# Optimization experiments

Measured on AMD Instinct MI355X. Metric: run time of the kernel, lower is better.

## Reference

```python
import math
import jax, jax.numpy as jnp
from jax import lax

D_MODEL = 1024
BATCH = 4
SEQ = 4096
DEPTH = 2

GRID_W = 64
CTX_LEN = 256
N_EVEN = (DEPTH + 1) // 2
N_ODD = DEPTH // 2
N_MOD = 6

N_Q_HEADS = 8
N_KV_HEADS = 2
Q_PER_KV = N_Q_HEADS // N_KV_HEADS
HEAD_DIM = 64
ATTN_WIDTH = N_Q_HEADS * HEAD_DIM
KV_WIDTH = N_KV_HEADS * HEAD_DIM
FOURIER_GROUPS = 8
FOURIER_GROUP_W = 64
FOURIER_WIDTH = FOURIER_GROUPS * FOURIER_GROUP_W
KV_START = FOURIER_WIDTH + ATTN_WIDTH
MIX_IN_WIDTH = KV_START + 2 * KV_WIDTH
MIX_OUT_WIDTH = FOURIER_WIDTH + ATTN_WIDTH
WINDOW = 128
BLOCK = 128
ATTN_SCALE = HEAD_DIM ** -0.5
ROPE_BASE = 10000.0
NEG_INF = -1e30

SSM_GROUP_W = 16
SSM_GROUPS = D_MODEL // SSM_GROUP_W
SSM_STATE = 64
DT_MIN = 0.001
DT_MAX = 0.1

FFN_MULT = 256
FFN_HIDDEN = -(-8 * D_MODEL // (3 * FFN_MULT)) * FFN_MULT
RMS_EPS = 1e-6


def rms_norm(x, g):
    x32 = x.astype(jnp.float32)
    y = x32 * lax.rsqrt(jnp.mean(x32 * x32, axis=-1, keepdims=True) + RMS_EPS)
    return (y * g.astype(jnp.float32)).astype(x.dtype)


def adaln(cond, w, b):
    return jnp.split(jax.nn.silu(cond) @ w + b, N_MOD, axis=-1)


def swiglu(h, w_gate, w_up, w_down):
    return (jax.nn.silu(h @ w_gate) * (h @ w_up)) @ w_down


def axial_rope(rows):
    t_row = jnp.repeat(jnp.arange(rows, dtype=jnp.float32), GRID_W)
    t_col = jnp.tile(jnp.arange(GRID_W, dtype=jnp.float32), rows)
    n_freq = HEAD_DIM // 4
    inv_freq = ROPE_BASE ** (-jnp.arange(n_freq, dtype=jnp.float32) / n_freq)
    ang = jnp.concatenate([t_row[:, None] * inv_freq, t_col[:, None] * inv_freq], axis=-1)
    return jnp.cos(ang), jnp.sin(ang)


def apply_rope(x, cos, sin):
    x32 = x.astype(jnp.float32)
    x1, x2 = x32[..., 0::2], x32[..., 1::2]
    cs, sn = cos[None, :, None, :], sin[None, :, None, :]
    out = jnp.stack([x1 * cs - x2 * sn, x1 * sn + x2 * cs], axis=-1).reshape(x.shape)
    return out.astype(x.dtype)


def fourier_mix(f):
    bn, t, _ = f.shape
    g = f.astype(jnp.float32).reshape(bn, t, FOURIER_GROUPS, FOURIER_GROUP_W)
    y = jnp.fft.fft2(g, axes=(1, 3), norm='ortho').real
    return y.reshape(bn, t, FOURIER_WIDTH).astype(f.dtype)


def sink_column(sink, lead_shape):
    s = sink.astype(jnp.float32).reshape(N_KV_HEADS, Q_PER_KV, 1, 1)
    return jnp.broadcast_to(s, lead_shape + (1,))


def window_attention(q, k, v, kc, vc, sink):
    bn, n_tok = q.shape[:2]
    n_ctx = kc.shape[1]
    nb = n_tok // BLOCK
    qb = q.reshape(bn, nb, BLOCK, N_KV_HEADS, Q_PER_KV, HEAD_DIM)

    def bands(t):
        tp = jnp.pad(t, ((0, 0), (BLOCK, BLOCK), (0, 0), (0, 0)))
        tp = tp.reshape(bn, nb + 2, BLOCK, N_KV_HEADS, HEAD_DIM)
        return jnp.concatenate([tp[:, :-2], tp[:, 1:-1], tp[:, 2:]], axis=2)

    kw, vw = bands(k), bands(v)
    s_win = jnp.einsum('bnqhgd,bnkhd->bnhgqk', qb, kw).astype(jnp.float32) * ATTN_SCALE
    s_ctx = jnp.einsum('bnqhgd,bchd->bnhgqc', qb, kc).astype(jnp.float32) * ATTN_SCALE
    qi = jnp.arange(BLOCK)[:, None]
    kj = jnp.arange(3 * BLOCK)[None, :]
    in_win = jnp.abs(kj - BLOCK - qi) <= WINDOW
    kpos = jnp.arange(nb)[:, None] * BLOCK + kj - BLOCK
    valid = in_win[None] & ((kpos >= 0) & (kpos < n_tok))[:, None, :]
    s_win = jnp.where(valid[None, :, None, None], s_win, NEG_INF)
    logits = jnp.concatenate([sink_column(sink, s_ctx.shape[:-1]), s_ctx, s_win], axis=-1)
    p = jax.nn.softmax(logits, axis=-1)
    p_ctx = p[..., 1:1 + n_ctx].astype(v.dtype)
    p_win = p[..., 1 + n_ctx:].astype(v.dtype)
    o = (jnp.einsum('bnhgqc,bchd->bnqhgd', p_ctx, vc)
         + jnp.einsum('bnhgqk,bnkhd->bnqhgd', p_win, vw))
    return o.reshape(bn, n_tok, ATTN_WIDTH)


def context_attention(qc, kc, vc, sink):
    bn, n_ctx = qc.shape[:2]
    q = qc.reshape(bn, n_ctx, N_KV_HEADS, Q_PER_KV, HEAD_DIM)
    s = jnp.einsum('bqhgd,bkhd->bhgqk', q, kc).astype(jnp.float32) * ATTN_SCALE
    p = jax.nn.softmax(jnp.concatenate([sink_column(sink, s.shape[:-1]), s], axis=-1), axis=-1)
    o = jnp.einsum('bhgqk,bkhd->bqhgd', p[..., 1:].astype(vc.dtype), vc)
    return o.reshape(bn, n_ctx, ATTN_WIDTH)


def fourier_attention_mix(h_lat, h_ctx, w_in, w_out, sink, cos, sin, with_ctx_out):
    bn, n_tok, _ = h_lat.shape
    n_ctx = h_ctx.shape[1]
    p = h_lat @ w_in
    f = p[..., :FOURIER_WIDTH]
    q = p[..., FOURIER_WIDTH:KV_START].reshape(bn, n_tok, N_Q_HEADS, HEAD_DIM)
    k = p[..., KV_START:KV_START + KV_WIDTH].reshape(bn, n_tok, N_KV_HEADS, HEAD_DIM)
    v = p[..., KV_START + KV_WIDTH:].reshape(bn, n_tok, N_KV_HEADS, HEAD_DIM)
    kvc = h_ctx @ w_in[:, KV_START:]
    kc = kvc[..., :KV_WIDTH].reshape(bn, n_ctx, N_KV_HEADS, HEAD_DIM)
    vc = kvc[..., KV_WIDTH:].reshape(bn, n_ctx, N_KV_HEADS, HEAD_DIM)
    q, k = apply_rope(q, cos, sin), apply_rope(k, cos, sin)
    o_lat = jnp.concatenate([fourier_mix(f), window_attention(q, k, v, kc, vc, sink)], axis=-1) @ w_out
    o_ctx = None
    if with_ctx_out:
        pc = h_ctx @ w_in[:, :KV_START]
        qc = pc[..., FOURIER_WIDTH:].reshape(bn, n_ctx, N_Q_HEADS, HEAD_DIM)
        o_ctx = jnp.concatenate([fourier_mix(pc[..., :FOURIER_WIDTH]),
                                 context_attention(qc, kc, vc, sink)], axis=-1) @ w_out
    return o_lat, o_ctx


def s5_discretize(a_re, a_im, log_dt, b_re, b_im):
    a_re, a_im = a_re.astype(jnp.float32), a_im.astype(jnp.float32)
    b_re, b_im = b_re.astype(jnp.float32), b_im.astype(jnp.float32)
    dt = jnp.exp(log_dt.astype(jnp.float32))[:, None]
    mag = jnp.exp(a_re * dt)
    abar_re, abar_im = mag * jnp.cos(a_im * dt), mag * jnp.sin(a_im * dt)
    nr, ni = abar_re - 1.0, abar_im
    den = a_re * a_re + a_im * a_im
    f_re = (nr * a_re + ni * a_im) / den
    f_im = (ni * a_re - nr * a_im) / den
    bbar_re = f_re[..., None] * b_re - f_im[..., None] * b_im
    bbar_im = f_re[..., None] * b_im + f_im[..., None] * b_re
    return abar_re, abar_im, bbar_re, bbar_im


def complex_scan(abar_re, abar_im, bu_re, bu_im, h0):
    if h0 is not None:
        h0_re, h0_im = h0
        bu_re = bu_re.at[0].add(abar_re * h0_re - abar_im * h0_im)
        bu_im = bu_im.at[0].add(abar_re * h0_im + abar_im * h0_re)
    n_t = bu_re.shape[0]
    a_re = jnp.broadcast_to(abar_re, (n_t, 1) + abar_re.shape)
    a_im = jnp.broadcast_to(abar_im, (n_t, 1) + abar_im.shape)

    def combine(e1, e2):
        ar1, ai1, br1, bi1 = e1
        ar2, ai2, br2, bi2 = e2
        return (ar1 * ar2 - ai1 * ai2, ar1 * ai2 + ai1 * ar2,
                ar2 * br1 - ai2 * bi1 + br2, ar2 * bi1 + ai2 * br1 + bi2)

    _, _, h_re, h_im = lax.associative_scan(combine, (a_re, a_im, bu_re, bu_im), axis=0)
    return h_re, h_im


def s5_drive(bbar_re, bbar_im, u):
    return (jnp.einsum('gph,tbgh->tbgp', bbar_re, u), jnp.einsum('gph,tbgh->tbgp', bbar_im, u))


def s5_readout(c_re, c_im, h_re, h_im):
    return jnp.einsum('ghp,tbgp->tbgh', c_re, h_re) - jnp.einsum('ghp,tbgp->tbgh', c_im, h_im)


def s5_glu(y, like, glu_w):
    n_t, bn = y.shape[:2]
    y = y.reshape(n_t, bn, D_MODEL).transpose(1, 0, 2).astype(like.dtype)
    a, g = jnp.split(jax.nn.gelu(y) @ glu_w, 2, axis=-1)
    return a * jax.nn.sigmoid(g)


def s5_mix(h_lat, h_ctx, a_re, a_im, log_dt, b_re, b_im, c_re, c_im, d_skip, glu_w, with_ctx_out):
    bn = h_lat.shape[0]

    def time_major(t):
        return t.astype(jnp.float32).transpose(1, 0, 2).reshape(t.shape[1], bn, SSM_GROUPS, SSM_GROUP_W)

    u_lat, u_ctx = time_major(h_lat), time_major(h_ctx)
    d_g = d_skip.astype(jnp.float32).reshape(SSM_GROUPS, SSM_GROUP_W)
    y_lat = d_g * u_lat
    y_ctx = d_g * u_ctx if with_ctx_out else None
    for direction in range(2):
        abar_re, abar_im, bbar_re, bbar_im = s5_discretize(
            a_re[direction], a_im[direction], log_dt[direction], b_re[direction], b_im[direction])
        cr, ci = c_re[direction].astype(jnp.float32), c_im[direction].astype(jnp.float32)
        seq_ctx = u_ctx if direction == 0 else u_ctx[::-1]
        seq_lat = u_lat if direction == 0 else u_lat[::-1]
        hc_re, hc_im = complex_scan(abar_re, abar_im, *s5_drive(bbar_re, bbar_im, seq_ctx), None)
        hl_re, hl_im = complex_scan(abar_re, abar_im, *s5_drive(bbar_re, bbar_im, seq_lat),
                                    (hc_re[-1], hc_im[-1]))
        yl = s5_readout(cr, ci, hl_re, hl_im)
        y_lat = y_lat + (yl if direction == 0 else yl[::-1])
        if with_ctx_out:
            yc = s5_readout(cr, ci, hc_re, hc_im)
            y_ctx = y_ctx + (yc if direction == 0 else yc[::-1])
    o_lat = s5_glu(y_lat, h_lat, glu_w)
    o_ctx = s5_glu(y_ctx, h_ctx, glu_w) if with_ctx_out else None
    return o_lat, o_ctx


def setup_inputs(seed: int = 0) -> dict:
    key = jax.random.key(seed)
    ks = jax.random.split(key, 23)
    f32 = jnp.float32
    D, F, G, P, H = D_MODEL, FFN_HIDDEN, SSM_GROUPS, SSM_STATE, SSM_GROUP_W

    def nrm(k, shape, std):
        return std * jax.random.normal(k, shape, f32)

    return {
        'x': nrm(ks[0], (BATCH, SEQ, D), 1.0),
        'c': nrm(ks[1], (BATCH, D), 1.0),
        'ctx': nrm(ks[2], (BATCH, CTX_LEN, D), 1.0),
        'c_ctx': nrm(ks[3], (D,), 1.0),
        'mod_w': nrm(ks[4], (DEPTH, D, N_MOD * D), 0.5 * D ** -0.5),
        'mod_b': nrm(ks[5], (DEPTH, N_MOD * D), 0.02),
        'norm_g': 1.0 + nrm(ks[6], (DEPTH, 2, D), 0.02),
        'ffn_w_gate': nrm(ks[7], (DEPTH, D, F), D ** -0.5),
        'ffn_w_up': nrm(ks[8], (DEPTH, D, F), D ** -0.5),
        'ffn_w_down': nrm(ks[9], (DEPTH, F, D), F ** -0.5),
        'mix_w_in': nrm(ks[10], (N_EVEN, D, MIX_IN_WIDTH), D ** -0.5),
        'mix_w_out': nrm(ks[11], (N_EVEN, MIX_OUT_WIDTH, D), MIX_OUT_WIDTH ** -0.5),
        'attn_sink': nrm(ks[12], (N_EVEN, N_Q_HEADS), 0.5),
        'ssm_a_re': -0.5 + nrm(ks[13], (N_ODD, 2, G, P), 0.01),
        'ssm_a_im': jnp.pi * jnp.arange(P, dtype=f32) + nrm(ks[14], (N_ODD, 2, G, P), 0.01),
        'ssm_log_dt': jax.random.uniform(ks[15], (N_ODD, 2, G), f32, math.log(DT_MIN), math.log(DT_MAX)),
        'ssm_b_re': nrm(ks[16], (N_ODD, 2, G, P, H), (2 * H) ** -0.5),
        'ssm_b_im': nrm(ks[17], (N_ODD, 2, G, P, H), (2 * H) ** -0.5),
        'ssm_c_re': nrm(ks[18], (N_ODD, 2, G, H, P), 0.5),
        'ssm_c_im': nrm(ks[19], (N_ODD, 2, G, H, P), 0.5),
# ... rest of the reference not shown
```

## Files before the change

kernel.hip:

```cpp
#include <hip/hip_runtime.h>
#include <hip/hip_cooperative_groups.h>
#include <cstdio>
namespace cg = cooperative_groups;

#define LAS __attribute__((address_space(3)))
typedef unsigned short bf16_t;
typedef short bf16x8 __attribute__((ext_vector_type(8)));
typedef float f32x4 __attribute__((ext_vector_type(4)));
typedef float f32x16 __attribute__((ext_vector_type(16)));
typedef unsigned u32x4 __attribute__((ext_vector_type(4)));
typedef unsigned u32x2 __attribute__((ext_vector_type(2)));

constexpr int NT = 512;
constexpr int DM_ = 1024, SEQ_ = 4096, NB_ = 4, CTXL = 256, FF = 2816;
constexpr int NLAT = NB_ * SEQ_;
constexpr int NCTX = NB_ * CTXL;
constexpr int NTOK = NLAT + NCTX;
constexpr int GROWS = 1088;
constexpr int SROWS = 1280;

constexpr size_t MiB = 1u << 20;
constexpr size_t O_WINA = 0;
constexpr size_t O_WINB = O_WINA + 1280ull * 1024 * 2;
constexpr size_t O_WOUT = O_WINB + 768ull * 1024 * 2;
// ... 401 lines not shown
                const float rinv = S[ai * 128 + wr * 64 + m * 16 + fr];
#pragma unroll
                for (int bj = 0; bj < 2; ++bj)
#pragma unroll
                    for (int n = 0; n < 2; ++n) *(f32x4*)(op + (size_t)(ai * 128 + m * 16) * 1024 + bj * 128 + 4 * n) = acc[ai][bj][m][n] * rinv * fv[bj][n];
            }
    }
};
struct EpiResNorm {
    static constexpr bool AFTER_DRAIN = true;
    const float* X; float* H; const float* gate; const float* ng; const float* mods_l; bf16_t* XNo; float* xss; unsigned* pcnt; unsigned* tmo;
    __device__ __forceinline__ void fused(Acc& acc, const Unit& u, int wr, int wc, int fr, int fq, LAS unsigned char* lds, int wid, int lane) const {
        LAS float* P = (LAS float*)lds; LAS float* S = (LAS float*)(lds + 8192);
        const int row0 = u.arow + wr * 64 + fr, col0 = u.brow + wc * 32 + fq * 8, b = row0 >> 12;
        const float* ip = X + (size_t)row0 * 1024 + col0; float* op = H + (size_t)row0 * 1024 + col0;
        {
            const float* gp = gate + b * 6144 + col0; f32x4 gv[2][2];
#pragma unroll
            for (int bj = 0; bj < 2; ++bj)
#pragma unroll
                for (int n = 0; n < 2; ++n) gv[bj][n] = *(const f32x4*)(gp + bj * 128 + 4 * n);
#pragma unroll
            for (int ai = 0; ai < 2; ++ai)
#pragma unroll
                for (int m = 0; m < 4; ++m) {
                    float s = 0.f;
#pragma unroll
                    for (int bj = 0; bj < 2; ++bj)
#pragma unroll
                        for (int n = 0; n < 2; ++n) {
                            const f32x4 hv = *(const f32x4*)(ip + (size_t)(ai * 128 + m * 16) * 1024 + bj * 128 + 4 * n);
                            const f32x4 h = hv + gv[bj][n] * acc[ai][bj][m][n]; acc[ai][bj][m][n] = h;
                            *(f32x4*)(op + (size_t)(ai * 128 + m * 16) * 1024 + bj * 128 + 4 * n) = h;
                            s += (h[0] * h[0] + h[1] * h[1]) + (h[2] * h[2] + h[3] * h[3]);
                        }
                    s += __shfl_xor(s, 16); s += __shfl_xor(s, 32);
                    if (fq == 0) P[(ai * 128 + wr * 64 + m * 16 + fr) * 4 + wc] = s;
                }
        }
        asm volatile("s_waitcnt lgkmcnt(0)" ::: "memory"); __builtin_amdgcn_s_barrier(); asm volatile("" ::: "memory");
        const int row = wid * 32 + (lane & 31);
        if (lane < 32) {
            const float t = (P[row * 4 + 0] + P[row * 4 + 1]) + (P[row * 4 + 2] + P[row * 4 + 3]);
            __hip_atomic_store((unsigned*)xss + ((size_t)(u.arow + row) * 4 + u.pn), __float_as_uint(t), __ATOMIC_RELAXED, __HIP_MEMORY_SCOPE_AGENT);
        }
        asm volatile("s_waitcnt vmcnt(0)" ::: "memory");
        if (lane == 0) __hip_atomic_fetch_add(pcnt + 64 * u.pm, 1u, __ATOMIC_RELAXED, __HIP_MEMORY_SCOPE_AGENT);
        if (wid == 0) {
            unsigned sp = 0;
            while ((unsigned)__builtin_amdgcn_readfirstlane(__hip_atomic_load(pcnt + 64 * u.pm, __ATOMIC_RELAXED, __HIP_MEMORY_SCOPE_AGENT)) < 32u) {
                __builtin_amdgcn_s_sleep(2);
                if ((++sp & 1023u) == 0u) { if (__hip_atomic_load(tmo, __ATOMIC_RELAXED, __HIP_MEMORY_SCOPE_AGENT) != 0u) break; if (sp > (1u << 22)) { if (lane == 0) atomicAdd(tmo, 1u); break; } }
            }
            __builtin_amdgcn_fence(__ATOMIC_ACQUIRE, "agent");
        }
        asm volatile("s_waitcnt vmcnt(0) lgkmcnt(0)" ::: "memory"); __builtin_amdgcn_s_barrier(); asm volatile("" ::: "memory");
        if (lane < 32) {
            const unsigned* slot = (const unsigned*)xss + (size_t)(u.arow + row) * 4; float t = 0.f;
#pragma unroll
            for (int q = 0; q < 4; ++q) t += __uint_as_float(__hip_atomic_load(slot + q, __ATOMIC_RELAXED, __HIP_MEMORY_SCOPE_AGENT));
            S[row] = rsqrtf(t * (1.0f / 1024.0f) + 1e-6f);
        }
        asm volatile("s_waitcnt lgkmcnt(0)" ::: "memory"); __builtin_amdgcn_s_barrier(); asm volatile("" ::: "memory");
        bf16_t* xp = XNo + (size_t)row0 * 1024 + col0;
#pragma unroll
        for (int bj = 0; bj < 2; ++bj) {
            f32x4 mv[2], sv[2];
#pragma unroll
            for (int n = 0; n < 2; ++n) { const int c = col0 + bj * 128 + 4 * n; const f32x4 g4 = *(const f32x4*)(ng + c), s4 = *(const f32x4*)(mods_l + (size_t)b * 6144 + 4 * 1024 + c); sv[n] = *(const f32x4*)(mods_l + (size_t)b * 6144 + 3 * 1024 + c);
#pragma unroll
                for (int j = 0; j < 4; ++j) mv[n][j] = g4[j] * (1.0f + s4[j]); }
#pragma unroll
            for (int ai = 0; ai < 2; ++ai)
#pragma unroll
                for (int m = 0; m < 4; ++m) {
                    const float rinv = S[ai * 128 + wr * 64 + m * 16 + fr];
                    const f32x4 y0 = acc[ai][bj][m][0] * rinv * mv[0] + sv[0], y1 = acc[ai][bj][m][1] * rinv * mv[1] + sv[1];
                    *(u32x4*)(xp + (size_t)(ai * 128 + m * 16) * 1024 + bj * 128) = pack8(y0, y1);
                }
        }
    }
};
struct EpiPart {
    float* slab;
    __device__ __forceinline__ void operator()(const Acc& acc, const Unit& u, int wr, int wc, int fr, int fq) const {
        float* base = slab + (size_t)(u.kofs >> 8) * 1024 * 1024;
#pragma unroll
        for (int ai = 0; ai < 2; ++ai)
#pragma unroll
            for (int m = 0; m < 4; ++m) {
                const int row = u.arow + ai * 128 + wr * 64 + m * 16 + fr;
                float* op = base + (size_t)row * 1024;
#pragma unroll
                for (int bj = 0; bj < 2; ++bj) {
                    const int col = u.brow + bj * 128 + wc * 32 + fq * 8;
                    *(f32x4*)(op + col) = acc[ai][bj][m][0]; *(f32x4*)(op + col + 4) = acc[ai][bj][m][1];
                }
            }
    }
};
struct EpiSwiglu {
    bf16_t* ACT;
    __device__ __forceinline__ void operator()(const Acc& acc, const Unit& u, int wr, int wc, int fr, int fq) const {
#pragma unroll
        for (int ai = 0; ai < 2; ++ai)
#pragma unroll
            for (int m = 0; m < 4; ++m) {
                const int row = u.arow + ai * 128 + wr * 64 + m * 16 + fr;
                const int col = u.pn * 128 + wc * 32 + fq * 8;
                f32x4 o0, o1;
#pragma unroll
                for (int j = 0; j < 4; ++j) { o0[j] = siluf_(acc[ai][0][m][0][j]) * acc[ai][1][m][0][j]; o1[j] = siluf_(acc[ai][0][m][1][j]) * acc[ai][1][m][1][j]; }
                *(u32x4*)(ACT + (size_t)row * FF + col) = pack8(o0, o1);
            }
    }
};
struct EpiGlu {
    float* H; const float* gate;
    __device__ __forceinline__ void operator()(const Acc& acc, const Unit& u, int wr, int wc, int fr, int fq) const {
        const int b = u.arow >> 12; const int col = u.pn * 128 + wc * 32 + fq * 8;
        const float* gp = gate + b * 6144 + col;
        float* hp0 = H + (size_t)(u.arow + wr * 64 + fr) * 1024 + col;
        f32x4 gv[2];
#pragma unroll
        for (int n = 0; n < 2; ++n) gv[n] = *(const f32x4*)(gp + 4 * n);
#pragma unroll
        for (int ai = 0; ai < 2; ++ai) {
            f32x4 hv[4][2];
#pragma unroll
            for (int m = 0; m < 4; ++m)
#pragma unroll
                for (int n = 0; n < 2; ++n) hv[m][n] = *(const f32x4*)(hp0 + (size_t)(ai * 128 + m * 16) * 1024 + 4 * n);
#pragma unroll
            for (int m = 0; m < 4; ++m)
#pragma unroll
                for (int n = 0; n < 2; ++n) {
                    f32x4 o;
#pragma unroll
                    for (int j = 0; j < 4; ++j) o[j] = hv[m][n][j] + gv[n][j] * (acc[ai][0][m][n][j] * sigmoidf_(acc[ai][1][m][n][j]));
                    *(f32x4*)(hp0 + (size_t)(ai * 128 + m * 16) * 1024 + 4 * n) = o;
                }
        }
    }
};
struct EpiGluNorm {
    static constexpr bool AFTER_DRAIN = true;
    float* H; const float* gate; const float* ng; const float* mods_l; bf16_t* XNo; float* xss; unsigned* pcnt; unsigned* tmo;
    __device__ __forceinline__ void fused(Acc& acc, const Unit& u, int wr, int wc, int fr, int fq, LAS unsigned char* lds, int wid, int lane) const {
        LAS float* P = (LAS float*)lds; LAS float* S = (LAS float*)(lds + 8192);
        const int row0 = u.arow + wr * 64 + fr, col = u.pn * 128 + wc * 32 + fq * 8, b = row0 >> 12;
        float* hp = H + (size_t)row0 * 1024 + col;
        {
            const float* gp = gate + b * 6144 + col; f32x4 gv[2];
#pragma unroll
            for (int n = 0; n < 2; ++n) gv[n] = *(const f32x4*)(gp + 4 * n);
#pragma unroll
            for (int ai = 0; ai < 2; ++ai)
#pragma unroll
                for (int m = 0; m < 4; ++m) {
                    float s = 0.f;
#pragma unroll
                    for (int n = 0; n < 2; ++n) {
                        const f32x4 hv = *(const f32x4*)(hp + (size_t)(ai * 128 + m * 16) * 1024 + 4 * n); f32x4 o;
#pragma unroll
                        for (int j = 0; j < 4; ++j) o[j] = hv[j] + gv[n][j] * (acc[ai][0][m][n][j] * sigmoidf_(acc[ai][1][m][n][j]));
                        *(f32x4*)(hp + (size_t)(ai * 128 + m * 16) * 1024 + 4 * n) = o; acc[ai][0][m][n] = o;
                        s += (o[0] * o[0] + o[1] * o[1]) + (o[2] * o[2] + o[3] * o[3]);
                    }
                    s += __shfl_xor(s, 16); s += __shfl_xor(s, 32);
                    if (fq == 0) P[(ai * 128 + wr * 64 + m * 16 + fr) * 4 + wc] = s;
                }
        }
        asm volatile("s_waitcnt lgkmcnt(0)" ::: "memory"); __builtin_amdgcn_s_barrier(); asm volatile("" ::: "memory");
        const int row = wid * 32 + (lane & 31);
        if (lane < 32) {
            const float t = (P[row * 4 + 0] + P[row * 4 + 1]) + (P[row * 4 + 2] + P[row * 4 + 3]);
            __hip_atomic_store((unsigned*)xss + ((size_t)(u.arow + row) * 8 + u.pn), __float_as_uint(t), __ATOMIC_RELAXED, __HIP_MEMORY_SCOPE_AGENT);
        }
        asm volatile("s_waitcnt vmcnt(0)" ::: "memory");
        if (lane == 0) __hip_atomic_fetch_add(pcnt + 64 * u.pm, 1u, __ATOMIC_RELAXED, __HIP_MEMORY_SCOPE_AGENT);
// ... 221 lines not shown
        WinA[(size_t)(512 + grp * 64 + n) * 1024 + kt * 64 + kk] = f2bf(as);
    }
    __syncthreads();
}

__device__ __forceinline__ void p0_dft_item(const Params& p, int it, LAS float* L) {
    const int tid = otid();
    __syncthreads();
    for (int i = tid; i < 256; i += NT) L[i] = cospif((float)i / 128.0f);
    __syncthreads();
    if (it == 0) {
        bf16_t* D = (bf16_t*)(p.ws + O_D256);
        for (int idx = tid; idx < 512 * 512; idx += NT) {
            const int row = idx >> 9, col = idx & 511; const int ro = row >> 8, k = row & 255, cs = col >> 8, t = col & 255; const int ph = (k * t) & 255;
            const float C = L[ph], S = L[(ph - 64) & 255];
            const float v = ro == 0 ? (cs == 0 ? C : -S) : (cs == 0 ? -S : -C);
            D[idx] = f2bf(v);
        }
    } else {
        bf16_t* Dc = (bf16_t*)(p.ws + O_DC);
        for (int idx = tid; idx < 256 * 512; idx += NT) {
            const int k = idx >> 9, j = idx & 511, t = j & 255, cs = j >> 8; const int ph = (k * t) & 255;
            Dc[idx] = f2bf((cs ? -L[(ph - 64) & 255] : L[ph]) * (1.0f / 128.0f));
        }
    }
    __syncthreads();
}

constexpr int P0_S5 = 64, P0_ADA = 192, P0_FOLD = 128, P0_TR = 134, P0_DFT = 2, P0_MISC = 1;
constexpr int P0_ITEMS = P0_S5 + P0_ADA + P0_FOLD + P0_TR + P0_DFT + P0_MISC;

__device__ __forceinline__ void p0_transpose_dispatch(const Params& p, int it, LAS float* L) {
    unsigned char* ws = p.ws;
    const float* src; int ld, K, c0; bf16_t* dst; float scale = 1.0f;
    if (it < 16) { const int l = it >> 3; it &= 7; src = p.ffn_d + (size_t)l * FF * 1024; ld = 1024; K = FF; c0 = 128 * it; dst = (bf16_t*)(ws + (l ? O_WD1 : O_WD0)) + (size_t)(128 * it) * FF; }
    else {
        it -= 16;
        if (it < 4) { src = p.w_in; ld = 1280; K = 1024; c0 = 512 + 128 * it; dst = (bf16_t*)(ws + O_WINB) + (size_t)(128 * it) * 1024; scale = 0.125f * 1.4426950408889634f; }
        else if (it < 5) { src = p.w_in; ld = 1280; K = 1024; c0 = 1024; dst = (bf16_t*)(ws + O_WINB) + (size_t)512 * 1024; }
        else if (it < 6) { src = p.w_in; ld = 1280; K = 1024; c0 = 1152; dst = (bf16_t*)(ws + O_WINB) + (size_t)640 * 1024; }
        else if (it < 14) { it -= 6; src = p.w_out; ld = 1024; K = 1024; c0 = 128 * it; dst = (bf16_t*)(ws + O_WOUT) + (size_t)(128 * it) * 1024; }
        else if (it < 14 + 88) {
            it -= 14; const int l = it / 44; it -= l * 44;
            bf16_t* wgu = (bf16_t*)(ws + (l ? O_WGU1 : O_WGU0));
            const int up = it / 22, tile = it % 22;
            src = (up ? p.ffn_u : p.ffn_g) + (size_t)l * 1024 * FF; ld = FF; K = 1024; c0 = 128 * tile; dst = wgu + (size_t)(tile * 256 + up * 128) * 1024;
        } else {
            it -= 102; c0 = 128 * it; const int half = c0 >> 10, j = c0 & 1023;
            src = p.glu_w; ld = 2048; K = 1024; dst = (bf16_t*)(ws + O_GLU) + (size_t)((j >> 7) * 256 + half * 128) * 1024;
        }
    }
    p0_transpose(src, ld, K, c0, dst, scale, L);
}

__device__ __forceinline__ void p0_misc(const Params& p) {
    const int tid = otid();
    float* rc = (float*)(p.ws + O_ROPE); float* rs = rc + 1024;
    for (int i = tid; i < 1024; i += NT) { const int pp = i >> 4, f = i & 15; const float inv = powf(10000.0f, -(float)f / 16.0f); const float ang = (float)pp * inv; float s, c; sincosf(ang, &s, &c); rc[i] = c; rs[i] = s; }
}

__device__ __forceinline__ void p0_dispatch(const Params& p, int it, LAS float* L) {
    int i = it;
    if (i < 64) { p0_s5_item(p, i, L); return; } i -= 64;
    if (i < 16) { p0_transpose_dispatch(p, i, L); return; } i -= 16;
    if (i < 128) { p0_fold_item(p, i, L); return; } i -= 128;
    if (i < 118) { p0_transpose_dispatch(p, 16 + i, L); return; } i -= 118;
    if (i < 192) { p0_adaln_item(p, i, L); return; } i -= 192;
    if (i < 2) { p0_dft_item(p, i, L); return; } i -= 2;
    p0_misc(p);
}
__device__ __forceinline__ void phase_p0(const Params& p, LAS float* L, unsigned* qhead, volatile LAS unsigned* qslot) {
    for (;;) {
        __syncthreads();
        if (threadIdx.x == 0) qslot[0] = __hip_atomic_fetch_add(qhead, 1u, __ATOMIC_RELAXED, __HIP_MEMORY_SCOPE_AGENT);
        __syncthreads();
        const int it = (int)qslot[0];
        if (it >= P0_ITEMS) break;
        p0_dispatch(p, it, L);
    }
}

template <int MODE>
__device__ __forceinline__ void phase_norm(const float* src_lat, const float* src_ctx, int nrows, const float* ng, const float* mods_l, int sh_idx, int sc_idx, bf16_t* dstb, float* dstf,
                                           const float* part = nullptr, int npart = 0, const float* pgate = nullptr, float* hstore = nullptr, int row_first = 0) {
    const int tid_ = otid(); const int lane = tid_ & 63, wv = obid() * 8 + (tid_ >> 6), nw = gridDim.x * 8;
    for (int row = row_first + wv; row < nrows; row += nw) {
        const float* sp; int mr;
        if (row < NLAT) { sp = src_lat + (size_t)row * 1024; mr = row >> 12; } else { sp = src_ctx + (size_t)(row - NLAT) * 1024; mr = 4; }
        f32x4 v[4]; float ss = 0.f;
#pragma unroll
        for (int i = 0; i < 4; ++i) v[i] = *(const f32x4*)(sp + i * 256 + lane * 4);
        if (npart > 0 && row >= NLAT) {
#pragma unroll
            for (int i = 0; i < 4; ++i) {
                const int col = i * 256 + lane * 4; f32x4 s = {0.f, 0.f, 0.f, 0.f};
#pragma unroll 2
                for (int k = 0; k < npart; ++k) s += *(const f32x4*)(part + ((size_t)k * 1024 + (row - NLAT)) * 1024 + col);
                v[i] += *(const f32x4*)(pgate + col) * s;
                if (hstore) *(f32x4*)(hstore + (size_t)(row - NLAT) * 1024 + col) = v[i];
            }
        }
#pragma unroll
        for (int i = 0; i < 4; ++i) ss += v[i][0] * v[i][0] + v[i][1] * v[i][1] + v[i][2] * v[i][2] + v[i][3] * v[i][3];
#pragma unroll
        for (int o = 32; o >= 1; o >>= 1) ss += __shfl_xor(ss, o);
        const float rinv = rsqrtf(ss * (1.0f / 1024.0f) + 1e-6f);
#pragma unroll
        for (int i = 0; i < 4; ++i) {
            const int col = i * 256 + lane * 4; const f32x4 gv = *(const f32x4*)(ng + col); f32x4 y;
            if (MODE == 2) {
#pragma unroll
                for (int j = 0; j < 4; ++j) y[j] = v[i][j] * rinv * gv[j];
                *(f32x4*)(dstf + (size_t)row * 1024 + col) = y;
            } else {
                const f32x4 sh = *(const f32x4*)(mods_l + (size_t)mr * 6144 + sh_idx * 1024 + col), sc = *(const f32x4*)(mods_l + (size_t)mr * 6144 + sc_idx * 1024 + col);
#pragma unroll
                for (int j = 0; j < 4; ++j) y[j] = v[i][j] * rinv * gv[j] * (1.0f + sc[j]) + sh[j];
                u32x2 w; w.x = cvt_pk_bf16(y[0], y[1]); w.y = cvt_pk_bf16(y[2], y[3]);
                if (MODE == 0) *(u32x2*)(dstb + (size_t)row * 1024 + col) = w;
                else {
                    int lrow, s;
                    if (row < NLAT) { const int b = row >> 12, t = row & 4095; lrow = b * 256 + (t >> 4); s = t & 15; } else { const int r2 = row - NLAT, b = r2 >> 8, t = r2 & 255; lrow = 1024 + b * 16 + (t >> 4); s = t & 15; }
                    const int g = col >> 4, h2 = col & 15;
                    *(u32x2*)(dstb + ((size_t)g * GROWS + lrow) * 512 + s * 16 + h2) = w;
                }
            }
        }
    }
}

struct AttnFr { bf16x8 k[4]; bf16x8 v[4]; };
__device__ __forceinline__ void attn_load(AttnFr& f, const bf16_t* kp, const bf16_t* vp) {
#pragma unroll
    for (int kk = 0; kk < 4; ++kk) f.k[kk] = *(const bf16x8*)(kp + 16 * kk);
#pragma unroll
    for (int q = 0; q < 4; ++q) f.v[q] = *(const bf16x8*)(vp + q * 512);
}

__device__ __forceinline__ void attn_item(const Params& p, int item) {
    const int lane = otid() & 63, r = lane & 31, h = lane >> 5;
    const bf16_t* Q = (const bf16_t*)(p.ws + O_Q); const bf16_t* Kb = (const bf16_t*)(p.ws + O_K);
    const bf16_t* VT = (const bf16_t*)(p.ws + O_VT); const bf16_t* VTc = (const bf16_t*)(p.ws + O_VTC);
    bf16_t* MIX = (bf16_t*)(p.ws + O_MIX);
    int b, qt, hq, tok0, q0, ntile; bool isctx;
    if (item < 4096) { isctx = false; b = item >> 10; qt = (item >> 3) & 127; hq = item & 7; q0 = qt * 32; tok0 = b * 4096 + q0; ntile = 17; }
    else { const int it = item - 4096; isctx = true; b = it >> 6; qt = (it >> 3) & 7; hq = it & 7; q0 = qt * 32; tok0 = NLAT + b * 256 + q0; ntile = 8; }
    const int kvh = hq >> 2;
    bf16x8 qf[4];
    { const bf16_t* qp = Q + (size_t)(tok0 + r) * 512 + hq * 64 + h * 8;
#pragma unroll
      for (int kk = 0; kk < 4; ++kk) qf[kk] = *(const bf16x8*)(qp + 16 * kk); }
    float mrun = p.sink[hq] * 1.4426950408889634f, lrun = 1.0f;
    f32x16 o0, o1;
#pragma unroll
    for (int i = 0; i < 16; ++i) { o0[i] = 0.f; o1[i] = 0.f; }
    const int qpos = q0 + r;
    auto tile_ptrs = [&](int ti, const bf16_t*& kp, const bf16_t*& vp) {
        if (ti < 8) { kp = Kb + (size_t)(NLAT + b * 256 + 32 * ti + r) * 128 + kvh * 64 + h * 8; vp = VTc + (size_t)((b * 2 + kvh) * 8 + ti) * 2048 + lane * 8; }
        else { const int kbase = q0 - 128 + 32 * (ti - 8); const int kc = kbase < 0 ? 0 : (kbase > 4064 ? 4064 : kbase);
               kp = Kb + (size_t)(b * 4096 + kc + r) * 128 + kvh * 64 + h * 8; vp = VT + (size_t)((b * 2 + kvh) * 128 + (kc >> 5)) * 2048 + lane * 8; }
    };
    AttnFr cur, nxt;
    { const bf16_t *kp, *vp; tile_ptrs(0, kp, vp); attn_load(cur, kp, vp); }
    for (int ti = 0; ti < ntile; ++ti) {
        if (ti + 1 < ntile) { const bf16_t *kp, *vp; tile_ptrs(ti + 1, kp, vp); attn_load(nxt, kp, vp); }
        f32x16 s;
#pragma unroll
        for (int i = 0; i < 16; ++i) s[i] = 0.f;
#pragma unroll
        for (int kk = 0; kk < 4; ++kk) s = __builtin_amdgcn_mfma_f32_32x32x16_bf16(cur.k[kk], qf[kk], s, 0, 0, 0);
        if (ti >= 8) {
            const int kbase = q0 - 128 + 32 * (ti - 8);
            if (ti == 8 || ti == 16 || kbase < 0 || kbase > 4064) {
#pragma unroll
                for (int i = 0; i < 16; ++i) { const int kpos = kbase + (i & 3) + 8 * (i >> 2) + 4 * h; const int d = kpos - qpos; const bool ok = (kpos >= 0) && (kpos < 4096) && (d <= 128) && (d >= -128); s[i] = ok ? s[i] : -1e30f; }
            }
        }
        float mx = s[0];
#pragma unroll
        for (int i = 1; i < 16; ++i) mx = fmaxf(mx, s[i]);
        mx = fmaxf(mx, __shfl_xor(mx, 32));
        const float mnew = fmaxf(mrun, mx), alpha = __builtin_amdgcn_exp2f(mrun - mnew);
        float ps = 0.f; float pv[16];
#pragma unroll
        for (int i = 0; i < 16; ++i) { pv[i] = __builtin_amdgcn_exp2f(s[i] - mnew); ps += pv[i]; }
        ps += __shfl_xor(ps, 32);
        lrun = lrun * alpha + ps;
        if (__builtin_amdgcn_ballot_w64(mnew != mrun) != 0ull) {
#pragma unroll
            for (int i = 0; i < 16; ++i) { o0[i] *= alpha; o1[i] *= alpha; }
        }
        mrun = mnew;
        bf16x8 pf[2];
#pragma unroll
        for (int sidx = 0; sidx < 2; ++sidx) { u32x4 w; w.x = cvt_pk_bf16(pv[8 * sidx + 0], pv[8 * sidx + 1]); w.y = cvt_pk_bf16(pv[8 * sidx + 2], pv[8 * sidx + 3]); w.z = cvt_pk_bf16(pv[8 * sidx + 4], pv[8 * sidx + 5]); w.w = cvt_pk_bf16(pv[8 * sidx + 6], pv[8 * sidx + 7]); pf[sidx] = __builtin_bit_cast(bf16x8, w); }
#pragma unroll
        for (int sidx = 0; sidx < 2; ++sidx) {
            o0 = __builtin_amdgcn_mfma_f32_32x32x16_bf16(cur.v[sidx], pf[sidx], o0, 0, 0, 0);
            o1 = __builtin_amdgcn_mfma_f32_32x32x16_bf16(cur.v[2 + sidx], pf[sidx], o1, 0, 0, 0);
        }
        cur = nxt;
    }
    const float inv = 1.0f / lrun;
    bf16_t* op = MIX + (size_t)(tok0 + r) * 1024 + 512 + hq * 64;
#pragma unroll
    for (int rg = 0; rg < 4; ++rg) {
        const int d0 = 8 * rg + 4 * h;
        u32x2 w0, w1;
        w0.x = cvt_pk_bf16(o0[4 * rg] * inv, o0[4 * rg + 1] * inv); w0.y = cvt_pk_bf16(o0[4 * rg + 2] * inv, o0[4 * rg + 3] * inv);
        w1.x = cvt_pk_bf16(o1[4 * rg] * inv, o1[4 * rg + 1] * inv); w1.y = cvt_pk_bf16(o1[4 * rg + 2] * inv, o1[4 * rg + 3] * inv);
        *(u32x2*)(op + d0) = w0; *(u32x2*)(op + 32 + d0) = w1;
    }
}


__device__ __forceinline__ void phase_dft_combine(const Params& p, LAS float* L) {
    const int tid = otid(); const int G = gridDim.x, bx = obid();
    const bf16_t* I2 = (const bf16_t*)(p.ws + O_I2); bf16_t* MIX = (bf16_t*)(p.ws + O_MIX);
    constexpr float C16[16] = {1.0f, 0.92387953251f, 0.70710678119f, 0.38268343237f, 0.0f, -0.38268343237f, -0.70710678119f, -0.92387953251f, -1.0f, -0.92387953251f, -0.70710678119f, -0.38268343237f, 0.0f, 0.38268343237f, 0.70710678119f, 0.92387953251f};
    constexpr float S16[16] = {0.0f, 0.38268343237f, 0.70710678119f, 0.92387953251f, 1.0f, 0.92387953251f, 0.70710678119f, 0.38268343237f, 0.0f, -0.38268343237f, -0.70710678119f, -0.92387953251f, -1.0f, -0.92387953251f, -0.70710678119f, -0.38268343237f};
    for (int pair = bx; pair < 1024; pair += G) {
        const int b = pair >> 8, kp = pair & 255;
        __syncthreads();
        if (tid < 16) { float s, c; sincospif((float)(kp * tid) / 2048.0f, &s, &c); L[tid] = c; L[16 + tid] = s; }
        __syncthreads();
        const int c = tid;
        const u32x4* pr = (const u32x4*)(I2 + (size_t)kp * 32768 + (size_t)(b * 512 + c) * 16);
        const u32x4* pi = (const u32x4*)(I2 + (size_t)(256 + kp) * 32768 + (size_t)(b * 512 + c) * 16);
        const u32x4 r0 = pr[0], r1 = pr[1], i0 = pi[0], i1 = pi[1];
        const unsigned rw[8] = {r0.x, r0.y, r0.z, r0.w, r1.x, r1.y, r1.z, r1.w}, iw[8] = {i0.x, i0.y, i0.z, i0.w, i1.x, i1.y, i1.z, i1.w};
        float xr[16], xi[16];
#pragma unroll
        for (int r = 0; r < 16; ++r) {
            const float ire = __uint_as_float((r & 1) ? (rw[r >> 1] & 0xFFFF0000u) : (rw[r >> 1] << 16));
            const float iim = __uint_as_float((r & 1) ? (iw[r >> 1] & 0xFFFF0000u) : (iw[r >> 1] << 16));
            const float ct = L[r], st = L[16 + r];
            xr[r] = ire * ct + iim * st; xi[r] = iim * ct - ire * st;
        }
#pragma unroll
        for (int j = 0; j < 16; ++j) {
            float y = 0.f;
#pragma unroll
            for (int r = 0; r < 16; ++r) y += xr[r] * C16[(j * r) & 15] + xi[r] * S16[(j * r) & 15];
            MIX[(size_t)(b * 4096 + kp + 256 * j) * 1024 + c] = f2bf(y * (1.0f / 512.0f));
        }
    }
}

__device__ __forceinline__ void phase_scan(const Params& p, unsigned* gcnt, unsigned* tmo) {
    const int tid_ = otid(); const int lane = tid_ & 63, wave = tid_ >> 6;
    const bf16_t* S = (const bf16_t*)(p.ws + O_S); bf16_t* A2 = (bf16_t*)(p.ws + O_A2);
    const int nitems = 512;
    for (int item = obid() + gridDim.x * wave; item < nitems; item += gridDim.x * 8) {
        const int b = item >> 7, g = (item >> 1) & 63, dir = item & 1, pp = lane;
        if (gcnt) {
            if (lane == 0) { unsigned sp = 0; while (__hip_atomic_load(gcnt + 64 * g, __ATOMIC_RELAXED, __HIP_MEMORY_SCOPE_AGENT) < 5u) { __builtin_amdgcn_s_sleep(2);
                if ((++sp & 1023u) == 0u) { if (__hip_atomic_load(tmo, __ATOMIC_RELAXED, __HIP_MEMORY_SCOPE_AGENT) != 0u) break; if (sp > (1u << 22)) { atomicAdd(tmo, 1u); break; } } } }
            __builtin_amdgcn_fence(__ATOMIC_ACQUIRE, "agent");
        }
        const float dt = expf(p.log_dt[dir * 64 + g]);
        const float are = p.a_re[(dir * 64 + g) * 64 + pp], aim = p.a_im[(dir * 64 + g) * 64 + pp];
        const float mag = expf(are * dt * 16.0f); float sn, cs; sincosf(aim * dt * 16.0f, &sn, &cs);
        const float ar = mag * cs, ai = mag * sn;
        float hr = 0.f, hi = 0.f;
        const bf16_t* Sg = S + (size_t)g * SROWS * 256 + dir * 128 + pp;
        bf16_t* Ag = A2 + (size_t)g * GROWS * 512 + 256 + dir * 128 + pp;
        for (int i = 0; i < 16; ++i) {
            const int ch = dir ? 15 - i : i; const size_t lrow = 1024 + b * 16 + ch;
            const float sr = __uint_as_float((unsigned)Sg[lrow * 256] << 16), si = __uint_as_float((unsigned)Sg[lrow * 256 + 64] << 16);
            const float nr = ar * hr - ai * hi + sr, ni = ar * hi + ai * hr + si; hr = nr; hi = ni;
        }
        for (int i0 = 0; i0 < 256; i0 += 8) {
            float sr[8], si[8];
#pragma unroll
            for (int j = 0; j < 8; ++j) { const int ch = dir ? 255 - (i0 + j) : (i0 + j); const size_t lrow = b * 256 + ch; sr[j] = __uint_as_float((unsigned)Sg[lrow * 256] << 16); si[j] = __uint_as_float((unsigned)Sg[lrow * 256 + 64] << 16); }
#pragma unroll
            for (int j = 0; j < 8; ++j) {
                const int ch = dir ? 255 - (i0 + j) : (i0 + j); const size_t lrow = b * 256 + ch;
                Ag[lrow * 512] = f2bf(hr); Ag[lrow * 512 + 64] = f2bf(hi);
                const float nr = ar * hr - ai * hi + sr[j], ni = ar * hi + ai * hr + si[j]; hr = nr; hi = ni;
            }
        }
    }
}


#define XB_TMO      128
#define XB_XCNT(j)  (256  + 64 * (j))
#define XB_XSUB(j)  (1280 + 64 * (j))
#define XB_XGEN(j)  (2304 + 64 * (j))
#define XB_TOP      3328
#define XB_TOPGEN   3392
#define XCD_BAR_WORDS 3456
#define XB_SPIN_CAP (1u << 22)
__device__ __forceinline__ unsigned xb_ld(unsigned* p)              { return __hip_atomic_load(p, __ATOMIC_RELAXED, __HIP_MEMORY_SCOPE_AGENT); }
__device__ __forceinline__ unsigned xb_add(unsigned* p, unsigned v) { return __hip_atomic_fetch_add(p, v, __ATOMIC_RELAXED, __HIP_MEMORY_SCOPE_AGENT); }
__device__ __forceinline__ unsigned xb_xcc_id() { return (unsigned)__builtin_amdgcn_s_getreg((3 << 11) | 20) & 0xFu; }
#define XB_SPIN(cond, bar) do { unsigned _sp = 0; while (cond) { __builtin_amdgcn_s_sleep(1); \
    if ((++_sp & 255u) == 0u) { if (xb_ld(&(bar)[XB_TMO])) break; if (_sp > XB_SPIN_CAP) { atomicAdd(&(bar)[XB_TMO], 1u); break; } } } } while (0)
__device__ __forceinline__ unsigned xcd_barrier_complete(unsigned* bar, unsigned x) {
    const unsigned G = gridDim.x;
    unsigned sum, cnt, mine, sp = 0u;
    for (;;) {
        sum = 0u; cnt = 0u; mine = 0u;
        for (unsigned j = 0; j < 16; ++j) { const unsigned c = xb_ld(&bar[XB_XCNT(j)]); sum += c; cnt += (c > 0u) ? 1u : 0u; mine = (j == x) ? c : mine; }
        if (sum == G) break;
        __builtin_amdgcn_s_sleep(1);
        if ((++sp & 255u) == 0u) { if (xb_ld(&bar[XB_TMO])) break; if (sp > XB_SPIN_CAP) { atomicAdd(&bar[XB_TMO], 1u); break; } }
    }
    const unsigned nloc = mine > 0u ? mine : 1u, nx = cnt > 0u ? cnt : 1u;
    return nloc | (nx << 16);
}
__device__ __forceinline__ void xcd_barrier(unsigned* bar, volatile LAS unsigned* st) {
    asm volatile("s_waitcnt vmcnt(0)" ::: "memory");
    __syncthreads();
    if (threadIdx.x == 0) {
        __builtin_amdgcn_s_waitcnt(0);
        const unsigned x = xb_xcc_id();
        unsigned nloc = st[0], nx = st[1];
        if (nloc == 0u) { const unsigned pk = xcd_barrier_complete(bar, x); nloc = pk & 0xFFFFu; nx = pk >> 16; st[0] = nloc; st[1] = nx; }
        const unsigned old = xb_add(&bar[XB_XSUB(x)], 1u);
        const unsigned gen = old / nloc;
        if (old + 1u == (gen + 1u) * nloc) {
            __builtin_amdgcn_fence(__ATOMIC_RELEASE, "agent");
            asm volatile("s_waitcnt vmcnt(0)" ::: "memory");
            const unsigned og = xb_add(&bar[XB_TOP], 1u);
            const unsigned tg = og / nx;
            if (og + 1u == (tg + 1u) * nx) xb_add(&bar[XB_TOPGEN], 1u);
            else XB_SPIN(xb_ld(&bar[XB_TOPGEN]) == tg, bar);
            __builtin_amdgcn_fence(__ATOMIC_ACQUIRE, "agent");
            xb_add(&bar[XB_XGEN(x)], 1u);
            asm volatile("s_waitcnt vmcnt(0)" ::: "memory");
        } else {
            XB_SPIN(xb_ld(&bar[XB_XGEN(x)]) == gen, bar);
            __builtin_amdgcn_fence(__ATOMIC_ACQUIRE, "agent");
            asm volatile("s_waitcnt vmcnt(0)" ::: "memory");
        }
    }
    __syncthreads();
}

__global__ void __launch_bounds__(NT) fwd_megakernel(Params p) {
    extern __shared__ __attribute__((aligned(16))) unsigned char shm[];
    cg::grid_group grid = cg::this_grid();
    LAS unsigned char* lds = (LAS unsigned char*)shm;
    LAS float* L = (LAS float*)shm;
    unsigned char* ws = p.ws;
    const int G = gridDim.x;
    float* mods = (float*)(ws + O_MODS);
    float* hctx = (float*)(ws + O_HCTX);
    bf16_t* XN = (bf16_t*)(ws + O_XN);
    bf16_t* ACT = (bf16_t*)(ws + O_ACT);
    const float* mods1 = mods + 5 * 6144;
    unsigned* bar = (unsigned*)(ws + O_BAR);
    volatile LAS unsigned* bst = (volatile LAS unsigned*)(lds + pg8::STAGE_BYTES);
    if (threadIdx.x < 4) bst[threadIdx.x] = 0u;
    __syncthreads();
    if (threadIdx.x == 0) (void)xb_add(&bar[XB_XCNT(xb_xcc_id())], 1u);
#define GRID_BAR() xcd_barrier(bar, bst)

    {
    phase_p0(p, L, bar + 0, bst + 2);
    }
    grid.sync();
    {
    phase_norm<0>(p.x, p.ctx, NTOK, p.norm_g + 0, mods, 0, 1, XN, nullptr);
    }
    GRID_BAR();
    {
    const int bx = obid();
    {
        const bf16_t* WinA = (const bf16_t*)(ws + O_WINA);
        bf16_t *ZT = (bf16_t*)(ws + O_ZT), *ZTc = (bf16_t*)(ws + O_ZTC), *VT = (bf16_t*)(ws + O_VT), *VTc = (bf16_t*)(ws + O_VTC);
        { pg8::Gemm g1{WinA, XN, 1024, 1024, 16384}; pg8::Sched s1; s1.init(4, 64, G, bx, 3, 1024, 16384);
          EpiInA e1{ZT, ZTc, 0, 1}; pg8::gemm_phase(lds, g1, s1, e1); }
        { pg8::Gemm gb{XN, (const bf16_t*)(ws + O_WINB), 1024, 1024, 1024}; pg8::Sched sb; sb.init(68, 3, G, bx, 0, 1024, 1024);
          EpiInB eb{(bf16_t*)(ws + O_Q), (bf16_t*)(ws + O_K), (const float*)(ws + O_ROPE), (const float*)(ws + O_ROPE) + 1024, VT, VTc}; pg8::gemm_phase(lds, gb, sb, eb); }
        { pg8::Gemm g3{WinA, XN + (size_t)NLAT * 1024, 1024, 1024, 1024}; pg8::Sched s3; s3.init(4, 4, G, (bx + G - (204 % G)) % G, 0, 1024, 1024);
          EpiInA e3{ZT, ZTc, NLAT, 0}; pg8::gemm_phase(lds, g3, s3, e3); }
    }
    }
    GRID_BAR();
    {
    const int bx = obid();
    {
        { pg8::Gemm gd{(const bf16_t*)(ws + O_D256), (const bf16_t*)(ws + O_ZT), 512, 512, 512}; pg8::Sched sd; sd.init(2, 128, G, bx, 0, 512, 512);
          EpiI2 ed{(bf16_t*)(ws + O_I2)}; pg8::gemm_phase(lds, gd, sd, ed); }
        const int wv = bx * 8 + (otid() >> 6), nw = G * 8;
        for (int item = wv; item < 4352; item += nw) attn_item(p, item);
        __syncthreads();
        { pg8::Gemm gc{(const bf16_t*)(ws + O_DC), (const bf16_t*)(ws + O_ZTC), 512, 512, 512}; pg8::Sched sc; sc.init(1, 8, G, (bx + 8) % G, 0, 512, 512);
          EpiDft ec{(bf16_t*)(ws + O_MIX), 1}; pg8::gemm_phase(lds, gc, sc, ec); }
    }
    }
    GRID_BAR();
    phase_dft_combine(p, L);
    GRID_BAR();
    {
    const int bx = obid();
    {
        const bf16_t* MIX = (const bf16_t*)(ws + O_MIX);
        pg8::Gemm g{MIX, (const bf16_t*)(ws + O_WOUT), 1024, 1024, 1024}; pg8::Sched s; s.init(64, 4, G, bx, 0, 1024, 1024);
        if (G == 256) {
            EpiResNorm e{p.x, p.out, mods + 2 * 1024, p.norm_g + 1024, mods, XN, (float*)(ws + O_XSS), (unsigned*)(ws + O_PCNT) + 32, bar + XB_TMO};
            pg8::gemm_phase<EpiResNorm, true>(lds, g, s, e);
            __syncthreads();
        } else {
            EpiRes e{p.x, p.ctx, p.out, hctx, mods + 2 * 1024};
            pg8::gemm_phase(lds, g, s, e);
        }
        pg8::Gemm gc{MIX + (size_t)NLAT * 1024, (const bf16_t*)(ws + O_WOUT), 256, 1024, 1024}; pg8::Sched sc; sc.init(16, 4, G, bx, 2, 1024, 1024);
        EpiPart ec{(float*)(ws + O_XNP)};
        pg8::gemm_phase<EpiPart, false>(lds, gc, sc, ec);
    }
    }
    GRID_BAR();
    {
    phase_norm<0>(p.out, p.ctx, NTOK, p.norm_g + 1024, mods, 3, 4, XN, nullptr, (const float*)(ws + O_XNP), 4, mods + 4 * 6144 + 2 * 1024, hctx, G == 256 ? NLAT : 0);
    }
    GRID_BAR();
    {
    const int bx = obid();
    {
        pg8::Gemm g{XN, (const bf16_t*)(ws + O_WGU0), 1024, 1024, 1024}; pg8::Sched s; s.init(68, 22, G, bx, 0, 1024, 1024);
        EpiSwiglu e{ACT};
        pg8::gemm_phase(lds, g, s, e);
    }
    }
    GRID_BAR();
    {
    const int bx = obid();
    {
        pg8::Gemm g{ACT, (const bf16_t*)(ws + O_WD0), FF, FF, FF}; pg8::Sched s; s.init(64, 4, G, bx, 0, FF, FF);
        EpiRes e{p.out, hctx, p.out, hctx, mods + 5 * 1024};
        pg8::gemm_phase(lds, g, s, e);
        pg8::Gemm gc{ACT + (size_t)NLAT * FF, (const bf16_t*)(ws + O_WD0), 256, FF, FF}; pg8::Sched sc; sc.init(16, 11, G, bx, 2, FF, FF);
        EpiPart ec{(float*)(ws + O_PART)};
        pg8::gemm_phase<EpiPart, false>(lds, gc, sc, ec);
    }
    }
    GRID_BAR();
    {
    phase_norm<1>(p.out, hctx, NTOK, p.norm_g + 2048, mods1, 0, 1, (bf16_t*)(ws + O_A2), nullptr, (const float*)(ws + O_PART), 11, mods + 4 * 6144 + 5 * 1024, nullptr);
    }
    GRID_BAR();
    {
    const int bx = obid();
    {
        pg8::Gemm g{(const bf16_t*)(ws + O_A2), (const bf16_t*)(ws + O_WST), 256, 512, 256}; pg8::Sched s; s.init(5, 64, G, bx, 1, 512, 256);
        EpiState e{(bf16_t*)(ws + O_S)};
        pg8::gemm_phase<EpiState, false>(lds, g, s, e);
        unsigned* gcnt = (unsigned*)(ws + O_PCNT) + 48;
        asm volatile("s_waitcnt vmcnt(0)" ::: "memory");
        __syncthreads();
        if (threadIdx.x == 0) {
            __builtin_amdgcn_fence(__ATOMIC_RELEASE, "agent");
            asm volatile("s_waitcnt vmcnt(0)" ::: "memory");
            for (int L = bx; L < 320; L += G) (void)__hip_atomic_fetch_add(gcnt + 64 * (L / 5), 1u, __ATOMIC_RELAXED, __HIP_MEMORY_SCOPE_AGENT);
        }
        phase_scan(p, gcnt, bar + XB_TMO);
    }
    }
    GRID_BAR();
    {
    const int bx = obid();
    {
        pg8::Gemm g{(const bf16_t*)(ws + O_A2), (const bf16_t*)(ws + O_TT), 512, 512, 512}; pg8::Sched s; s.init(4, 64, G, bx, 1, 512, 512);
        EpiSout e{(bf16_t*)(ws + O_GY)};
        pg8::gemm_phase(lds, g, s, e);
    }
    }
    GRID_BAR();
    {
    const int bx = obid();
    {
        pg8::Gemm g{(const bf16_t*)(ws + O_GY), (const bf16_t*)(ws + O_GLU), 1024, 1024, 1024};
        if (G == 256) {
            EpiGluNorm e{p.out, mods1 + 2 * 1024, p.norm_g + 3072, mods1, XN, (float*)(ws + O_S), (unsigned*)(ws + O_PCNT) + 16, bar + XB_TMO};
            pg8::Sched s; s.init(64, 8, G, bx, 4, 1024, 1024); s.nwg = 256;
            pg8::gemm_phase<EpiGluNorm, true>(lds, g, s, e);
            __syncthreads();
            pg8::Sched s2; s2.init(64, 8, G, bx, 4, 1024, 1024); s2.base = 256;
            pg8::gemm_phase<EpiGluNorm, true>(lds, g, s2, e);
        } else {
            pg8::Sched s; s.init(64, 8, G, bx, 0, 1024, 1024);
            EpiGlu e{p.out, mods1 + 2 * 1024};
            pg8::gemm_phase(lds, g, s, e);
        }
    }
    }
    GRID_BAR();
    if (G != 256) {
    phase_norm<0>(p.out, hctx, NLAT, p.norm_g + 3072, mods1, 3, 4, XN, nullptr);
    GRID_BAR();
    }
    {
    const int bx = obid();
    {
        pg8::Gemm g{XN, (const bf16_t*)(ws + O_WGU1), 1024, 1024, 1024}; pg8::Sched s; s.init(64, 22, G, bx, 0, 1024, 1024);
        EpiSwiglu e{ACT};
        pg8::gemm_phase(lds, g, s, e);
    }
    }
    GRID_BAR();
    {
    const int bx = obid();
    {
        pg8::Gemm g{ACT, (const bf16_t*)(ws + O_WD1), FF, FF, FF}; pg8::Sched s; s.init(64, 4, G, bx, 0, FF, FF);
        if (G == 256) {
            EpiResFinal e{p.out, p.out, mods1 + 5 * 1024, p.final_g, (float*)(ws + O_XSS), (unsigned*)(ws + O_PCNT), bar + XB_TMO};
            pg8::gemm_phase<EpiResFinal, true>(lds, g, s, e);
        } else {
            EpiRes e{p.out, hctx, p.out, hctx, mods1 + 5 * 1024};
            pg8::gemm_phase(lds, g, s, e);
        }
    }
    }
    if (G != 256) {
    GRID_BAR();
    phase_norm<2>(p.out, hctx, NLAT, p.final_g, nullptr, 0, 0, nullptr, p.out);
    }
}

extern "C" void kernel_launch(void* const* d_in, const int* in_sizes, int n_in, void* d_out, int out_size, void* d_ws, size_t ws_size, hipStream_t stream) {
    constexpr int kLds = pg8::STAGE_BYTES + 16;
    static int grid_blocks = 0;
    if (grid_blocks == 0) {
        if (n_in != 23 || ws_size < WS_NEED) { fprintf(stderr, "kernel_launch: unexpected n_in %d or workspace %zu < %zu\n", n_in, ws_size, (size_t)WS_NEED); grid_blocks = -1; return; }
        int dev = 0, cus = 0, per_cu = 0;
        hipGetDevice(&dev);
        hipDeviceGetAttribute(&cus, hipDeviceAttributeMultiprocessorCount, dev);
        hipFuncSetAttribute((const void*)fwd_megakernel, hipFuncAttributeMaxDynamicSharedMemorySize, kLds);
        hipOccupancyMaxActiveBlocksPerMultiprocessor(&per_cu, (const void*)fwd_megakernel, NT, kLds);
        if (per_cu < 1) { fprintf(stderr, "kernel_launch: occupancy query says %d blocks/CU\n", per_cu); per_cu = 1; }
        grid_blocks = cus;
        (void)hipGetLastError();
    }
    if (grid_blocks < 0) return;
    if (hipMemsetAsync((char*)d_ws + O_BAR, 0, 16384 + 64 * 256, stream) != hipSuccess) { fprintf(stderr, "kernel_launch: memset of barrier words failed\n"); return; }
    Params p{};
    p.x = (const float*)d_in[0]; p.c = (const float*)d_in[1]; p.ctx = (const float*)d_in[2]; p.c_ctx = (const float*)d_in[3];
    p.mod_w = (const float*)d_in[4]; p.mod_b = (const float*)d_in[5]; p.norm_g = (const float*)d_in[6];
    p.ffn_g = (const float*)d_in[7]; p.ffn_u = (const float*)d_in[8]; p.ffn_d = (const float*)d_in[9];
    p.w_in = (const float*)d_in[10]; p.w_out = (const float*)d_in[11]; p.sink = (const float*)d_in[12];
// ... 9 lines not shown
```

Baseline: 1.179 ms.

## Store context split-K partials in bf16 and replace scan flag-wait with grid barrier

The split-K partial slabs for context rows (out-projection and FFN down-projection) are now written as bf16 instead of fp32, which halves their store and reload traffic in the following norm phase. The per-group atomic counters and spin-waits that let the S5 scan start while the state GEMM was still finishing are removed and replaced by a full grid barrier before the scan. The bf16 partials lose precision in the summed context residual. The barrier gives up the fine-grained overlap between the state GEMM and the scan but drops the atomics and polling.

```diff
diff --git a/kernel.hip b/kernel.hip
--- a/kernel.hip
+++ b/kernel.hip
@@ -507,20 +507,17 @@
     }
 };
 struct EpiPart {
-    float* slab;
+    bf16_t* slab;
     __device__ __forceinline__ void operator()(const Acc& acc, const Unit& u, int wr, int wc, int fr, int fq) const {
-        float* base = slab + (size_t)(u.kofs >> 8) * 1024 * 1024;
+        bf16_t* base = slab + (size_t)(u.kofs >> 8) * 1024 * 1024;
 #pragma unroll
         for (int ai = 0; ai < 2; ++ai)
 #pragma unroll
             for (int m = 0; m < 4; ++m) {
                 const int row = u.arow + ai * 128 + wr * 64 + m * 16 + fr;
-                float* op = base + (size_t)row * 1024;
-#pragma unroll
-                for (int bj = 0; bj < 2; ++bj) {
-                    const int col = u.brow + bj * 128 + wc * 32 + fq * 8;
-                    *(f32x4*)(op + col) = acc[ai][bj][m][0]; *(f32x4*)(op + col + 4) = acc[ai][bj][m][1];
-                }
+                bf16_t* op = base + (size_t)row * 1024;
+#pragma unroll
+                for (int bj = 0; bj < 2; ++bj) *(u32x4*)(op + u.brow + bj * 128 + wc * 32 + fq * 8) = pack8(acc[ai][bj][m][0], acc[ai][bj][m][1]);
             }
     }
 };
@@ -908,7 +905,7 @@
 
 template <int MODE>
 __device__ __forceinline__ void phase_norm(const float* src_lat, const float* src_ctx, int nrows, const float* ng, const float* mods_l, int sh_idx, int sc_idx, bf16_t* dstb, float* dstf,
-                                           const float* part = nullptr, int npart = 0, const float* pgate = nullptr, float* hstore = nullptr, int row_first = 0) {
+                                           const bf16_t* part = nullptr, int npart = 0, const float* pgate = nullptr, float* hstore = nullptr, int row_first = 0) {
     const int tid_ = otid(); const int lane = tid_ & 63, wv = obid() * 8 + (tid_ >> 6), nw = gridDim.x * 8;
     for (int row = row_first + wv; row < nrows; row += nw) {
         const float* sp; int mr;
@@ -921,7 +918,8 @@
             for (int i = 0; i < 4; ++i) {
                 const int col = i * 256 + lane * 4; f32x4 s = {0.f, 0.f, 0.f, 0.f};
 #pragma unroll 2
-                for (int k = 0; k < npart; ++k) s += *(const f32x4*)(part + ((size_t)k * 1024 + (row - NLAT)) * 1024 + col);
+                for (int k = 0; k < npart; ++k) { const u32x2 w = *(const u32x2*)(part + ((size_t)k * 1024 + (row - NLAT)) * 1024 + col);
+                    s[0] += __uint_as_float(w.x << 16); s[1] += __uint_as_float(w.x & 0xFFFF0000u); s[2] += __uint_as_float(w.y << 16); s[3] += __uint_as_float(w.y & 0xFFFF0000u); }
                 v[i] += *(const f32x4*)(pgate + col) * s;
                 if (hstore) *(f32x4*)(hstore + (size_t)(row - NLAT) * 1024 + col) = v[i];
             }
@@ -1073,17 +1071,12 @@
     }
 }
 
-__device__ __forceinline__ void phase_scan(const Params& p, unsigned* gcnt, unsigned* tmo) {
+__device__ __forceinline__ void phase_scan(const Params& p) {
     const int tid_ = otid(); const int lane = tid_ & 63, wave = tid_ >> 6;
     const bf16_t* S = (const bf16_t*)(p.ws + O_S); bf16_t* A2 = (bf16_t*)(p.ws + O_A2);
     const int nitems = 512;
     for (int item = obid() + gridDim.x * wave; item < nitems; item += gridDim.x * 8) {
         const int b = item >> 7, g = (item >> 1) & 63, dir = item & 1, pp = lane;
-        if (gcnt) {
-            if (lane == 0) { unsigned sp = 0; while (__hip_atomic_load(gcnt + 64 * g, __ATOMIC_RELAXED, __HIP_MEMORY_SCOPE_AGENT) < 5u) { __builtin_amdgcn_s_sleep(2);
-                if ((++sp & 1023u) == 0u) { if (__hip_atomic_load(tmo, __ATOMIC_RELAXED, __HIP_MEMORY_SCOPE_AGENT) != 0u) break; if (sp > (1u << 22)) { atomicAdd(tmo, 1u); break; } } } }
-            __builtin_amdgcn_fence(__ATOMIC_ACQUIRE, "agent");
-        }
         const float dt = expf(p.log_dt[dir * 64 + g]);
         const float are = p.a_re[(dir * 64 + g) * 64 + pp], aim = p.a_im[(dir * 64 + g) * 64 + pp];
         const float mag = expf(are * dt * 16.0f); float sn, cs; sincosf(aim * dt * 16.0f, &sn, &cs);
@@ -1236,13 +1229,13 @@
             pg8::gemm_phase(lds, g, s, e);
         }
         pg8::Gemm gc{MIX + (size_t)NLAT * 1024, (const bf16_t*)(ws + O_WOUT), 256, 1024, 1024}; pg8::Sched sc; sc.init(16, 4, G, bx, 2, 1024, 1024);
-        EpiPart ec{(float*)(ws + O_XNP)};
+        EpiPart ec{(bf16_t*)(ws + O_XNP)};
         pg8::gemm_phase<EpiPart, false>(lds, gc, sc, ec);
     }
     }
     GRID_BAR();
     {
-    phase_norm<0>(p.out, p.ctx, NTOK, p.norm_g + 1024, mods, 3, 4, XN, nullptr, (const float*)(ws + O_XNP), 4, mods + 4 * 6144 + 2 * 1024, hctx, G == 256 ? NLAT : 0);
+    phase_norm<0>(p.out, p.ctx, NTOK, p.norm_g + 1024, mods, 3, 4, XN, nullptr, (const bf16_t*)(ws + O_XNP), 4, mods + 4 * 6144 + 2 * 1024, hctx, G == 256 ? NLAT : 0);
     }
     GRID_BAR();
     {
@@ -1261,13 +1254,13 @@
         EpiRes e{p.out, hctx, p.out, hctx, mods + 5 * 1024};
         pg8::gemm_phase(lds, g, s, e);
         pg8::Gemm gc{ACT + (size_t)NLAT * FF, (const bf16_t*)(ws + O_WD0), 256, FF, FF}; pg8::Sched sc; sc.init(16, 11, G, bx, 2, FF, FF);
-        EpiPart ec{(float*)(ws + O_PART)};
+        EpiPart ec{(bf16_t*)(ws + O_PART)};
         pg8::gemm_phase<EpiPart, false>(lds, gc, sc, ec);
     }
     }
     GRID_BAR();
     {
-    phase_norm<1>(p.out, hctx, NTOK, p.norm_g + 2048, mods1, 0, 1, (bf16_t*)(ws + O_A2), nullptr, (const float*)(ws + O_PART), 11, mods + 4 * 6144 + 5 * 1024, nullptr);
+    phase_norm<1>(p.out, hctx, NTOK, p.norm_g + 2048, mods1, 0, 1, (bf16_t*)(ws + O_A2), nullptr, (const bf16_t*)(ws + O_PART), 11, mods + 4 * 6144 + 5 * 1024, nullptr);
     }
     GRID_BAR();
     {
@@ -1276,16 +1269,11 @@
         pg8::Gemm g{(const bf16_t*)(ws + O_A2), (const bf16_t*)(ws + O_WST), 256, 512, 256}; pg8::Sched s; s.init(5, 64, G, bx, 1, 512, 256);
         EpiState e{(bf16_t*)(ws + O_S)};
         pg8::gemm_phase<EpiState, false>(lds, g, s, e);
-        unsigned* gcnt = (unsigned*)(ws + O_PCNT) + 48;
-        asm volatile("s_waitcnt vmcnt(0)" ::: "memory");
-        __syncthreads();
-        if (threadIdx.x == 0) {
-            __builtin_amdgcn_fence(__ATOMIC_RELEASE, "agent");
-            asm volatile("s_waitcnt vmcnt(0)" ::: "memory");
-            for (int L = bx; L < 320; L += G) (void)__hip_atomic_fetch_add(gcnt + 64 * (L / 5), 1u, __ATOMIC_RELAXED, __HIP_MEMORY_SCOPE_AGENT);
-        }
-        phase_scan(p, gcnt, bar + XB_TMO);
-    }
+    }
+    }
+    GRID_BAR();
+    {
+    phase_scan(p);
     }
     GRID_BAR();
     {
```

Measured after the change: 1.159 ms. About the same (-1.7%).
